# Performance work log

Hardware: AMD Instinct MI355X
Metric: run time of the kernel (lower is better)

The kernel has to match this reference:

```python
"""One inference step of a hybrid decoder trunk (RetNet retention || HGRN2 gated linear recurrence, gated merge, SwiGLU FFN).

Each layer:  h = RMSNorm(x);  one combined input projection h @ w_in whose columns are partitioned into
  retention q,k (RET_HEADS x RET_DK), v and swish gate (RET_HEADS x RET_DV),
  HGRN2 query, forget logits (HG_HEADS x HG_DK), input and output gate (HG_HEADS x HG_DV),
  two per-channel merge-gate logits (D_MODEL each).
  Retention (rotary q/k, per-head decay gamma_h = 1 - 2^(-5-h), chunkwise recurrent form) -> per-head RMSNorm -> swish gate -> w_ret_out (to D_MODEL).
  HGRN2 (f = lb + (1-lb) sigmoid(z), S_t = diag(f_t) S_{t-1} + (1-f_t) i_t^T, o_t = S_t^T q_t, chunkwise form) -> per-head RMSNorm -> swish gate -> w_hgrn_out (to D_MODEL).
  merged = sigmoid(g_a) * y_ret + sigmoid(g_b) * y_hgrn;  x = x + merged @ w_out
  x = x + SwiGLU(RMSNorm(x));  final RMSNorm after the trunk.

Inputs:
  x_prompt   (BATCH, SEQ, D_MODEL)          new sequences, positions 0..SEQ-1
  x_sample   (DEC_BATCH, DEC_SEQ, D_MODEL)  new tokens at positions PAST_LEN..PAST_LEN+DEC_SEQ-1
  state_ret  (DEPTH, DEC_BATCH, RET_HEADS, RET_DK, RET_DV)  retention state after PAST_LEN tokens
  state_hgrn (DEPTH, DEC_BATCH, HG_HEADS, HG_DK, HG_DV)     HGRN2 state after PAST_LEN tokens
  weights stacked along a leading DEPTH axis.
Outputs (tuple):
  y_prompt          (BATCH, SEQ, D_MODEL)
  y_sample          (DEC_BATCH, DEC_SEQ, D_MODEL)
  state_ret_prompt  (DEPTH, BATCH, RET_HEADS, RET_DK, RET_DV)
  state_hgrn_prompt (DEPTH, BATCH, HG_HEADS, HG_DK, HG_DV)
  state_ret_sample  (DEPTH, DEC_BATCH, RET_HEADS, RET_DK, RET_DV)
  state_hgrn_sample (DEPTH, DEC_BATCH, HG_HEADS, HG_DK, HG_DV)
"""
import math
import jax, jax.numpy as jnp
from jax import lax
import numpy as np

D_MODEL = 2048
BATCH = 4
SEQ = 2048
DEPTH = 1
DEC_BATCH = 128
DEC_SEQ = 1
PAST_LEN = 16384

RET_HEADS = 8
RET_DK = 128
RET_DV = 256
RET_QK = RET_HEADS * RET_DK
RET_V = RET_HEADS * RET_DV
RET_CHUNK = 128
ROPE_BASE = 10000.0
HG_HEADS = 8
HG_DK = 128
HG_DV = 128
HG_K = HG_HEADS * HG_DK
HG_V = HG_HEADS * HG_DV
HG_CHUNK = 16
D_FF = -(-8 * D_MODEL // (3 * 256)) * 256
EPS = 1e-6

IN_SIZES = [RET_QK, RET_QK, RET_V, RET_V, HG_K, HG_K, HG_V, HG_V, D_MODEL, D_MODEL]
IN_TOTAL = int(sum(IN_SIZES))
IN_OFFSETS = [int(o) for o in np.cumsum(IN_SIZES)[:-1]]


def rms_norm(x, g):
    xf = x.astype(jnp.float32)
    y = xf * lax.rsqrt(jnp.mean(xf * xf, axis=-1, keepdims=True) + EPS)
    return (y * g.astype(jnp.float32)).astype(x.dtype)


def head_rms(o):
    return o * lax.rsqrt(jnp.mean(o * o, axis=-1, keepdims=True) + EPS)


def to_heads(a, n_heads):
    B, T, _ = a.shape
    return a.reshape(B, T, n_heads, -1).transpose(0, 2, 1, 3).astype(jnp.float32)


def from_heads(a):
    B, H, T, d = a.shape
    return a.transpose(0, 2, 1, 3).reshape(B, T, H * d)


def rotary(x, pos):
    half = x.shape[-1] // 2
    inv_freq = ROPE_BASE ** (-jnp.arange(half, dtype=jnp.float32) / half)
    ang = pos.astype(jnp.float32)[:, None] * inv_freq[None, :]
    cos, sin = jnp.cos(ang), jnp.sin(ang)
    x1, x2 = x[..., :half], x[..., half:]
    return jnp.concatenate([x1 * cos - x2 * sin, x2 * cos + x1 * sin], axis=-1)


def split_chunks(a, n_chunks, c):
    B, H, T, d = a.shape
    return a.reshape(B, H, n_chunks, c, d).transpose(2, 0, 1, 3, 4)


def merge_chunks(a):
    N, B, H, C, d = a.shape
    return a.transpose(1, 2, 0, 3, 4).reshape(B, H, N * C, d)


def retention_chunkwise(q, k, v, s0, log_gamma):
    '''o_n = sum_{m<=n} gamma^(n-m) (q_n . k_m) v_m + carried state; q,k (B,H,T,dk), v (B,H,T,dv), s0 (B,H,dk,dv).'''
    B, H, T, _ = q.shape
    C = math.gcd(T, RET_CHUNK)
    N = T // C
    idx = jnp.arange(C, dtype=jnp.float32)
    diff = idx[:, None] - idx[None, :]
    lg = log_gamma[:, None, None]
    decay_mask = jnp.where(diff >= 0, jnp.exp(jnp.maximum(diff, 0.0) * lg), 0.0)
    q_decay = jnp.exp((idx + 1.0)[None, :] * log_gamma[:, None])[..., None]
    k_decay = jnp.exp((C - 1.0 - idx)[None, :] * log_gamma[:, None])[..., None]
    chunk_decay = jnp.exp(C * log_gamma)[:, None, None]

    def step(S, blk):
        qc, kc, vc = blk
        scores = jnp.einsum('bhnd,bhmd->bhnm', qc, kc) * decay_mask
        o = (jnp.einsum('bhnm,bhme->bhne', scores, vc)
             + jnp.einsum('bhnd,bhde->bhne', qc * q_decay, S))
        S = chunk_decay * S + jnp.einsum('bhmd,bhme->bhde', kc * k_decay, vc)
        return S, o

    S, o = lax.scan(step, s0, (split_chunks(q, N, C), split_chunks(k, N, C), split_chunks(v, N, C)))
    return merge_chunks(o), S


def hgrn2_chunkwise(q, k, logf, v, s0):
    '''S_t = diag(f_t) S_{t-1} + k_t^T v_t, o_t = S_t^T q_t; q,k,logf (B,H,T,dk), v (B,H,T,dv), s0 (B,H,dk,dv).'''
    B, H, T, _ = q.shape
    C = math.gcd(T, HG_CHUNK)
    N = T // C
    pos = jnp.arange(C)
    causal = (pos[:, None] >= pos[None, :])[:, :, None]

    def step(S, blk):
        qc, kc, lfc, vc = blk
        b = jnp.cumsum(lfc, axis=-2)
        rel = jnp.where(causal, b[:, :, :, None, :] - b[:, :, None, :, :], -jnp.inf)
        A = jnp.einsum('bhnd,bhmd,bhnmd->bhnm', qc, kc, jnp.exp(rel))
        o = (jnp.einsum('bhnm,bhme->bhne', A, vc)
             + jnp.einsum('bhnd,bhde->bhne', qc * jnp.exp(b), S))
        b_last = b[:, :, -1:, :]
        S = (jnp.exp(b_last[:, :, 0, :])[..., None] * S
             + jnp.einsum('bhmd,bhme->bhde', kc * jnp.exp(b_last - b), vc))
        return S, o

    blocks = (split_chunks(q, N, C), split_chunks(k, N, C), split_chunks(logf, N, C), split_chunks(v, N, C))
    S, o = lax.scan(step, s0, blocks)
    return merge_chunks(o), S


def decoder_layer(x, pos, s_ret, s_hg, lb, w_in, w_ret_out, w_hgrn_out, w_out,
                  norm_mix, norm_ffn, hgrn_norm, w_ffn_in, w_ffn_out):
    h = rms_norm(x, norm_mix)
    proj = h @ w_in
    rq, rk, rv, rg, hq, hf, hi, hg, ga, gb = jnp.split(proj, IN_OFFSETS, axis=-1)

    log_gamma = jnp.log(1.0 - 2.0 ** (-5.0 - jnp.arange(RET_HEADS, dtype=jnp.float32)))
    q = rotary(to_heads(rq, RET_HEADS), pos)
    k = rotary(to_heads(rk, RET_HEADS), pos) * (RET_DK ** -0.5)
    v = to_heads(rv, RET_HEADS)
    o_r, s_ret_new = retention_chunkwise(q, k, v, s_ret.astype(jnp.float32), log_gamma)
    o_r = from_heads(head_rms(o_r)) * jax.nn.silu(rg.astype(jnp.float32))
    y_a = o_r.astype(x.dtype) @ w_ret_out

    lbh = lb.reshape(HG_HEADS, 1, HG_DK)
    z = to_heads(hf, HG_HEADS)
    logf = jnp.logaddexp(jnp.log(lbh), jnp.log1p(-lbh) + jax.nn.log_sigmoid(z))
    k_in = (1.0 - lbh) * jax.nn.sigmoid(-z)
    qh = jax.nn.silu(to_heads(hq, HG_HEADS))
    o_h, s_hg_new = hgrn2_chunkwise(qh, k_in, logf, to_heads(hi, HG_HEADS), s_hg.astype(jnp.float32))
    o_h = head_rms(o_h) * hgrn_norm.astype(jnp.float32)
    o_h = from_heads(o_h) * jax.nn.silu(hg.astype(jnp.float32))
    y_b = o_h.astype(x.dtype) @ w_hgrn_out

    merged = jax.nn.sigmoid(ga) * y_a + jax.nn.sigmoid(gb) * y_b
    x = x + merged @ w_out

    h2 = rms_norm(x, norm_ffn)
    g, u = jnp.split(h2 @ w_ffn_in, [D_FF], axis=-1)
    x = x + (jax.nn.silu(g) * u) @ w_ffn_out
    return x, s_ret_new, s_hg_new


def setup_inputs(seed: int = 0) -> dict:
    key = jax.random.key(seed)
    ks = jax.random.split(key, 16)
    f32 = jnp.float32
    nrm = lambda k, shape, s: (jax.random.normal(k, shape, f32) * s)
    return {
        'x_prompt': nrm(ks[0], (BATCH, SEQ, D_MODEL), 1.0),
        'x_sample': nrm(ks[1], (DEC_BATCH, DEC_SEQ, D_MODEL), 1.0),
        'state_ret': nrm(ks[2], (DEPTH, DEC_BATCH, RET_HEADS, RET_DK, RET_DV), 0.5),
        'state_hgrn': nrm(ks[3], (DEPTH, DEC_BATCH, HG_HEADS, HG_DK, HG_DV), 0.5),
        'w_in': nrm(ks[4], (DEPTH, D_MODEL, IN_TOTAL), D_MODEL ** -0.5),
        'w_ret_out': nrm(ks[5], (DEPTH, RET_V, D_MODEL), RET_V ** -0.5),
        'w_hgrn_out': nrm(ks[6], (DEPTH, HG_V, D_MODEL), HG_V ** -0.5),
        'w_out': nrm(ks[7], (DEPTH, D_MODEL, D_MODEL), D_MODEL ** -0.5),
        'norm_mix': 1.0 + nrm(ks[8], (DEPTH, D_MODEL), 0.02),
        'norm_ffn': 1.0 + nrm(ks[9], (DEPTH, D_MODEL), 0.02),
        'hgrn_norm': 1.0 + nrm(ks[10], (DEPTH, HG_DV), 0.02),
        'hgrn_lb_logits': nrm(ks[11], (DEPTH + 1, HG_K), 0.5),
        'w_ffn_in': nrm(ks[12], (DEPTH, D_MODEL, 2 * D_FF), D_MODEL ** -0.5),
        'w_ffn_out': nrm(ks[13], (DEPTH, D_FF, D_MODEL), D_FF ** -0.5),
        'norm_final': 1.0 + nrm(ks[14], (D_MODEL,), 0.02),
    }


def reference(x_prompt, x_sample, state_ret, state_hgrn, w_in, w_ret_out, w_hgrn_out, w_out,
              norm_mix, norm_ffn, hgrn_norm, hgrn_lb_logits, w_ffn_in, w_ffn_out, norm_final):
    lower_bounds = jnp.cumsum(jax.nn.softmax(hgrn_lb_logits.astype(jnp.float32), axis=0), axis=0)

    pos_prompt = jnp.arange(x_prompt.shape[1])
    pos_sample = PAST_LEN + jnp.arange(x_sample.shape[1])
    b_prompt = x_prompt.shape[0]

    xp, xs = x_prompt, x_sample
    ret_p, hg_p, ret_s, hg_s = [], [], [], []
    for l in range(DEPTH):
        lw = (w_in[l], w_ret_out[l], w_hgrn_out[l], w_out[l], norm_mix[l], norm_ffn[l],
              hgrn_norm[l], w_ffn_in[l], w_ffn_out[l])
        zr = jnp.zeros((b_prompt, RET_HEADS, RET_DK, RET_DV), jnp.float32)
        zh = jnp.zeros((b_prompt, HG_HEADS, HG_DK, HG_DV), jnp.float32)
        xp, sr, sh = decoder_layer(xp, pos_prompt, zr, zh, lower_bounds[l], *lw)
        ret_p.append(sr.astype(state_ret.dtype))
        hg_p.append(sh.astype(state_hgrn.dtype))
        xs, sr, sh = decoder_layer(xs, pos_sample, state_ret[l], state_hgrn[l], lower_bounds[l], *lw)
        ret_s.append(sr.astype(state_ret.dtype))
        hg_s.append(sh.astype(state_hgrn.dtype))

    y_prompt = rms_norm(xp, norm_final)
    y_sample = rms_norm(xs, norm_final)
    return (y_prompt, y_sample, jnp.stack(ret_p), jnp.stack(hg_p), jnp.stack(ret_s), jnp.stack(hg_s))
```

## Files before the change

### kernel.hip

```cpp
#include <hip/hip_runtime.h>
#include <cstdio>
#include <cstdint>
constexpr int DMODEL = 2048, MROWS = 8320, MPAD = 8448, NIN = 14336, DFF = 5632, NWAVES = 8;
constexpr float EPS = 1e-6f;
constexpr size_t MiB = 1u << 20;
constexpr size_t WS_CTL = 0, CTL_ZERO_BYTES = 1 * MiB;
constexpr size_t WS_WRO = 1 * MiB, WS_WHO = 9 * MiB, WS_WOUT = 13 * MiB, WS_WFI = 21 * MiB, WS_WFO = 65 * MiB, WS_WIN = 87 * MiB;
constexpr size_t WS_XB = 143 * MiB;
constexpr size_t WS_Q = 176 * MiB, WS_K = WS_Q + 8448ull * 1024 * 2, WS_V = 209 * MiB, WS_RG = 242 * MiB, WS_HQ = 275 * MiB, WS_LOGF = WS_HQ + 8448ull * 1024 * 2;
constexpr size_t WS_HI = WS_LOGF + 8448ull * 1024 * 4, WS_HG = WS_HI + 8448ull * 1024 * 2, WS_GA = WS_HG + 8448ull * 1024 * 2, WS_GB = WS_GA + 8448ull * 2048 * 2;
constexpr size_t WS_KVLOC = WS_GB + 8448ull * 2048 * 2;
constexpr size_t WS_HSLOC = WS_KVLOC + 64 * MiB;
constexpr size_t WS_OH = WS_HSLOC + 32 * MiB;
constexpr size_t WS_MISC = WS_OH + 8448ull * 1024 * 2;
constexpr size_t WS_RR1 = WS_MISC, WS_COS = WS_RR1 + 64 * 1024, WS_SIN = WS_COS + 2049 * 64 * 4 + 256, WS_LB = WS_SIN + 2049 * 64 * 4 + 256, WS_BTOT = WS_LB + 4096, WS_END = WS_BTOT + 512 * 128 * 4;
constexpr size_t WS_OR = WS_XB;
constexpr size_t WS_SRT = WS_WIN, WS_SHT = WS_WIN + 32 * MiB;
constexpr size_t WS_YT = WS_KVLOC;
constexpr size_t WS_MG = WS_Q;
constexpr size_t WS_X1B = WS_V;
constexpr size_t WS_ACT = WS_RG;
static_assert(WS_GB + 8448ull * 2048 * 2 == WS_KVLOC && WS_K + 8448ull * 1024 * 2 == WS_V && WS_V + 8448ull * 2048 * 2 == WS_RG && WS_RG + 8448ull * 2048 * 2 == WS_HQ, "map");
static_assert(WS_YT + 8448ull * 2048 * 4 <= WS_OH && WS_ACT + 8448ull * 5632 * 2 <= WS_GA && WS_END <= 541 * MiB, "map2");
constexpr int CW_BAR = 4096;
// ... 387 lines not shown
        GAS unsigned long long* o8 = (GAS unsigned long long*)(XB + (size_t)m * 2048) + F.lane;
        if (m < MROWS) {
            const float* xrow = m < 8192 ? A.in[0] + (size_t)m * 2048 : A.in[1] + (size_t)(m - 8192) * 2048;
            const GAS f32x4* xr = (const GAS f32x4*)xrow + F.lane;
            f32x4 v[8]; float s = 0.f;
#pragma unroll
            for (int j = 0; j < 8; ++j) { v[j] = xr[64 * j]; s += (v[j].x * v[j].x + v[j].y * v[j].y) + (v[j].z * v[j].z + v[j].w * v[j].w); }
            const float rr = 1.0f / sqrtf(wave_sum(s) * (1.0f / 2048.0f) + EPS);
#pragma unroll
            for (int j = 0; j < 8; ++j) o8[64 * j] = (unsigned long long)pk2(v[j].x * rr, v[j].y * rr) | ((unsigned long long)pk2(v[j].z * rr, v[j].w * rr) << 32);
        } else {
#pragma unroll
            for (int j = 0; j < 8; ++j) o8[64 * j] = 0ull;
        }
    }
    { float* COS = (float*)(ws + WS_COS); float* SIN = (float*)(ws + WS_SIN);
      for (int i = (F.vcu * NWAVES + F.wave) * 64 + F.lane; i < 2049 * 64; i += F.G * NWAVES * 64) { const int p = i >> 6, j = i & 63; const int pos = p < 2048 ? p : 16384;
          const float inv = powf(10000.0f, -(float)j / 64.0f); const float ang = (float)pos * inv; float sn, cs; sincosf(ang, &sn, &cs); COS[i] = cs; SIN[i] = sn; } }
    { float* LB = (float*)(ws + WS_LB); const int i = (F.vcu * NWAVES + F.wave) * 64 + F.lane; if (i < 1024) { const float l0 = A.in[11][i], l1 = A.in[11][1024 + i]; LB[i] = 1.0f / (1.0f + expf(l1 - l0)); } }
}
typedef short bf16x4v __attribute__((ext_vector_type(4)));
#define MFMA16(a, b, c) __builtin_amdgcn_mfma_f32_16x16x32_bf16((a), (b), (c), 0, 0, 0)
constexpr int TP = 136;
constexpr size_t OUT_YS = 8192ull * 2048, OUT_SRP = 8320ull * 2048, OUT_SHP = OUT_SRP + 4ull * 8 * 128 * 256, OUT_SRS = OUT_SHP + 4ull * 8 * 128 * 128, OUT_SHS = OUT_SRS + 128ull * 8 * 128 * 256;
__device__ __forceinline__ int tsw(int r, int m) { return r * TP + ((r >> 3) << 3) + m; }
__device__ __forceinline__ int tsw64(int r, int m) { return r * 72 + ((r >> 3) << 3) + m; }
constexpr int TSZ128 = 128 * TP + 128, TSZ64R = 64 * TP + 64, TSZ32R = 32 * TP + 32, TSZ256 = 256 * TP + 256, TSZ64T = 128 * 72 + 128;
__device__ __forceinline__ float lg2gamma(int h) { return log2f(1.0f - exp2f(-5.0f - (float)h)); }
__device__ __forceinline__ float bfe(const v4u& w, int j) { const unsigned x = w[j >> 1]; return __uint_as_float((j & 1) ? (x & 0xffff0000u) : (x << 16)); }
__device__ __forceinline__ bf16x8 pack_f8(const float* v) { v4u w; w.x = pk2(v[0], v[1]); w.y = pk2(v[2], v[3]); w.z = pk2(v[4], v[5]); w.w = pk2(v[6], v[7]); return __builtin_bit_cast(bf16x8, w); }

__device__ __forceinline__ void p2_ret_unit(Frame& F, int u) {
    unsigned char* ws = F.ws;
    const int es = u & 3, h = (u >> 2) & 7, b = u >> 5;
    const int w = F.wave, l15 = F.lane & 15, g = F.lane >> 4, et = w & 3, dh = w >> 2;
    LAS bf16* KT = (LAS bf16*)F.lds; LAS bf16* VT = KT + TSZ128;
    const bf16* Kg = (const bf16*)(ws + WS_K); const bf16* Vg = (const bf16*)(ws + WS_V);
    const float* COS = (const float*)(ws + WS_COS); const float* SIN = (const float*)(ws + WS_SIN);
    const float lg = lg2gamma(h), cd = exp2f(128.0f * lg);
    const int dc = F.tid & 7, m0 = F.tid >> 3;
    v4u ka[2], kb[2], va[2]; f32x4 cc[2][2], sn[2][2];
#define P2R_LOAD(c) do { _Pragma("unroll") for (int _i = 0; _i < 2; ++_i) { const int _m = m0 + 64 * _i, _r = b * 2048 + (c) * 128 + _m, _pos = (c) * 128 + _m, _d0 = 8 * dc; \
        const bf16* _kp = Kg + (size_t)_r * 1024 + h * 128 + _d0; ka[_i] = *(const v4u*)_kp; kb[_i] = *(const v4u*)(_kp + 64); va[_i] = *(const v4u*)(Vg + (size_t)_r * 2048 + h * 256 + 64 * es + _d0); \
        cc[_i][0] = *(const f32x4*)(COS + _pos * 64 + _d0); cc[_i][1] = *(const f32x4*)(COS + _pos * 64 + _d0 + 4); sn[_i][0] = *(const f32x4*)(SIN + _pos * 64 + _d0); sn[_i][1] = *(const f32x4*)(SIN + _pos * 64 + _d0 + 4); } } while (0)
    f32x4 S[4];
#pragma unroll
    for (int j = 0; j < 4; ++j) S[j] = (f32x4){0.f, 0.f, 0.f, 0.f};
    const float dec2[2] = {exp2f((float)(127 - m0) * lg), exp2f((float)(63 - m0) * lg)};
    P2R_LOAD(0);
    for (int c = 0; c < 16; ++c) {
        __syncthreads();
#pragma unroll
        for (int i = 0; i < 2; ++i) { const int m = m0 + 64 * i; const float dec = dec2[i];
            LAS bf16* k1 = KT + tsw(8 * dc, m); LAS bf16* k2 = KT + tsw(64 + 8 * dc, m); LAS bf16* vt = VT + tsw(8 * dc, m);
#pragma unroll
            for (int j = 0; j < 8; ++j) { const float x1 = bfe(ka[i], j), x2 = bfe(kb[i], j), cj = cc[i][j >> 2][j & 3], sj = sn[i][j >> 2][j & 3];
                k1[j * TP] = (bf16)f2bf((x1 * cj - x2 * sj) * dec); k2[j * TP] = (bf16)f2bf((x2 * cj + x1 * sj) * dec);
                vt[j * TP] = (bf16)((va[i][j >> 1] >> (16 * (j & 1))) & 0xffffu); } }
        if (c + 1 < 16) P2R_LOAD(c + 1);
        __syncthreads();
        f32x4 kv[4];
#pragma unroll
        for (int j = 0; j < 4; ++j) kv[j] = (f32x4){0.f, 0.f, 0.f, 0.f};
#pragma unroll
        for (int ks = 0; ks < 4; ++ks) { const bf16x8 bfr = *(const LAS bf16x8*)&VT[tsw(16 * et + l15, 32 * ks + 8 * g)];
#pragma unroll
            for (int j = 0; j < 4; ++j) { const bf16x8 af = *(const LAS bf16x8*)&KT[tsw(16 * (4 * dh + j) + l15, 32 * ks + 8 * g)]; kv[j] = MFMA16(af, bfr, kv[j]); } }
        bf16* st = (bf16*)(ws + WS_SRT) + ((size_t)((b * 8 + h) * 16 + c) * 256 + 64 * es + 16 * et + l15) * 128 + 64 * dh + 4 * g;
#pragma unroll
        for (int j = 0; j < 4; ++j) { v2u p; p.x = pk2(S[j][0], S[j][1]); p.y = pk2(S[j][2], S[j][3]); *(v2u*)(st + 16 * j) = p; S[j] = S[j] * cd + kv[j]; }
    }
#undef P2R_LOAD
    float* fo = F.out + OUT_SRP + ((size_t)(b * 8 + h) * 128 + 64 * dh + 4 * g) * 256 + 64 * es + 16 * et + l15;
#pragma unroll
    for (int j = 0; j < 4; ++j)
#pragma unroll
        for (int reg = 0; reg < 4; ++reg) fo[(size_t)(16 * j + reg) * 256] = S[j][reg];
}
__device__ __forceinline__ void p2_hg_unit(Frame& F, int u) {
    unsigned char* ws = F.ws;
    const int es = u & 3, h = (u >> 2) & 7, b = u >> 5;
    const int w = F.wave, l15 = F.lane & 15, g = F.lane >> 4, et = w & 1, dp = w >> 1;
    LAS bf16* KT = (LAS bf16*)F.lds; LAS bf16* VT = KT + TSZ128; LAS float* LQ = (LAS float*)(VT + TSZ32R); LAS float* BT = LQ + 4 * 128;
    const float* Z = (const float*)(ws + WS_LOGF); const bf16* HI = (const bf16*)(ws + WS_HI);
    const int d = F.tid & 127, q = F.tid >> 7; const float oml = 1.0f - ((const float*)(ws + WS_LB))[h * 128 + d];
    float z[32]; v4u va;
#define P2H_LOAD(sc) do { const int _r0 = b * 2048 + (sc) * 128; _Pragma("unroll") for (int _i = 0; _i < 32; ++_i) z[_i] = Z[(size_t)(_r0 + 32 * q + _i) * 1024 + h * 128 + d]; \
        va = *(const v4u*)(HI + (size_t)(_r0 + (F.tid >> 2)) * 1024 + h * 128 + 32 * es + 8 * (F.tid & 3)); } while (0)
    f32x4 S[2]; S[0] = (f32x4){0.f, 0.f, 0.f, 0.f}; S[1] = (f32x4){0.f, 0.f, 0.f, 0.f};
    P2H_LOAD(0);
    for (int sc = 0; sc < 16; ++sc) {
        float lf[32], kin[32]; float L = 0.f;
#pragma unroll
        for (int i = 0; i < 32; ++i) { kin[i] = oml * __builtin_amdgcn_rcpf(1.0f + __expf(z[i])); lf[i] = __logf(1.0f - kin[i]); L += lf[i]; }
        __syncthreads();
        LQ[q * 128 + d] = L;
#pragma unroll
        for (int j = 0; j < 8; ++j) VT[tsw(8 * (F.tid & 3), F.tid >> 2) + j * TP] = (bf16)((va[j >> 1] >> (16 * (j & 1))) & 0xffffu);
        if (sc + 1 < 16) P2H_LOAD(sc + 1);
        __syncthreads();
        float run = 0.f;
#pragma unroll
        for (int q2 = 1; q2 < 4; ++q2) if (q2 > q) run += LQ[q2 * 128 + d];
#pragma unroll
        for (int blk = 3; blk >= 0; --blk) { float v[8];
#pragma unroll
            for (int jj = 7; jj >= 0; --jj) { const int i = 8 * blk + jj; v[jj] = kin[i] * __expf(run); run += lf[i]; }
            *(LAS bf16x8*)&KT[tsw(d, 32 * q + 8 * blk)] = pack_f8(v); }
        if (q == 0) BT[d] = run;
        __syncthreads();
        f32x4 hs[2]; hs[0] = (f32x4){0.f, 0.f, 0.f, 0.f}; hs[1] = (f32x4){0.f, 0.f, 0.f, 0.f};
#pragma unroll
        for (int ks = 0; ks < 4; ++ks) { const bf16x8 bfr = *(const LAS bf16x8*)&VT[tsw(16 * et + l15, 32 * ks + 8 * g)];
#pragma unroll
            for (int j = 0; j < 2; ++j) { const bf16x8 af = *(const LAS bf16x8*)&KT[tsw(16 * (2 * dp + j) + l15, 32 * ks + 8 * g)]; hs[j] = MFMA16(af, bfr, hs[j]); } }
        bf16* st = (bf16*)(ws + WS_SHT) + ((size_t)((b * 8 + h) * 16 + sc) * 128 + 32 * es + 16 * et + l15) * 128 + 32 * dp + 4 * g;
#pragma unroll
        for (int j = 0; j < 2; ++j) { v2u p; p.x = pk2(S[j][0], S[j][1]); p.y = pk2(S[j][2], S[j][3]); *(v2u*)(st + 16 * j) = p;
            const f32x4 bt = *(const LAS f32x4*)&BT[16 * (2 * dp + j) + 4 * g];
#pragma unroll
            for (int reg = 0; reg < 4; ++reg) S[j][reg] = S[j][reg] * __expf(bt[reg]) + hs[j][reg]; }
    }
#undef P2H_LOAD
    float* fo = F.out + OUT_SHP + ((size_t)(b * 8 + h) * 128 + 32 * dp + 4 * g) * 128 + 32 * es + 16 * et + l15;
#pragma unroll
    for (int j = 0; j < 2; ++j)
#pragma unroll
        for (int reg = 0; reg < 4; ++reg) fo[(size_t)(16 * j + reg) * 128] = S[j][reg];
}
__device__ __forceinline__ void p2_sret_all(Frame& F, const Args& A) {
    unsigned char* ws = F.ws;
    LAS float* qs = (LAS float*)F.lds; LAS float* ks = qs + 128; LAS float* vs = ks + 128; LAS float* ored = vs + 256;
    const bf16* Q = (const bf16*)(ws + WS_Q); const bf16* K = (const bf16*)(ws + WS_K); const bf16* V = (const bf16*)(ws + WS_V);
    const int e4 = F.tid & 63, dq = F.tid >> 6;
    int it = F.vcu; if (it >= 1024) return;
    f32x4 s[16];
    { const float* Sin = A.in[2] + (size_t)it * 128 * 256;
#pragma unroll
      for (int i = 0; i < 16; ++i) s[i] = *(const f32x4*)(Sin + (size_t)(16 * dq + i) * 256 + 4 * e4); }
    for (; it < 1024; it += F.G) {
        const int h = it & 7, b = it >> 3, r = 8192 + b;
        __syncthreads();
        if (F.tid < 64) { const int d = F.tid; const float cs = ((const float*)(ws + WS_COS))[2048 * 64 + d], sn = ((const float*)(ws + WS_SIN))[2048 * 64 + d];
            const float q1 = bf2f(Q[(size_t)r * 1024 + h * 128 + d]), q2 = bf2f(Q[(size_t)r * 1024 + h * 128 + 64 + d]), k1 = bf2f(K[(size_t)r * 1024 + h * 128 + d]), k2 = bf2f(K[(size_t)r * 1024 + h * 128 + 64 + d]);
            qs[d] = q1 * cs - q2 * sn; qs[d + 64] = q2 * cs + q1 * sn; ks[d] = k1 * cs - k2 * sn; ks[d + 64] = k2 * cs + k1 * sn; }
        else if (F.tid >= 256) { const int e = F.tid - 256; vs[e] = bf2f(V[(size_t)r * 2048 + h * 256 + e]); }
        __syncthreads();
        const float gam = 1.0f - exp2f(-5.0f - (float)h);
        float* Sout = F.out + OUT_SRS + (size_t)it * 128 * 256;
        const f32x4 v4 = *(const LAS f32x4*)&vs[4 * e4]; f32x4 o = (f32x4){0.f, 0.f, 0.f, 0.f};
#pragma unroll
        for (int i = 0; i < 16; ++i) { const int d = 16 * dq + i; s[i] = s[i] * gam + v4 * ks[d]; *(f32x4*)(Sout + (size_t)d * 256 + 4 * e4) = s[i]; o += s[i] * qs[d]; }
        *(LAS f32x4*)&ored[dq * 256 + 4 * e4] = o;
        if (it + F.G < 1024) { const float* Sin = A.in[2] + (size_t)(it + F.G) * 128 * 256;
#pragma unroll
            for (int i = 0; i < 16; ++i) s[i] = *(const f32x4*)(Sin + (size_t)(16 * dq + i) * 256 + 4 * e4); }
        __syncthreads();
        if (F.wave == 0) { float oo[4]; float ss = 0.f;
#pragma unroll
            for (int k = 0; k < 4; ++k) { const int e = F.lane + 64 * k; float t = 0.f;
#pragma unroll
                for (int j = 0; j < 8; ++j) t += ored[j * 256 + e];
                oo[k] = t; ss += t * t; }
            const float rr = 1.0f / sqrtf(wave_sum(ss) * (1.0f / 256.0f) + EPS);
            const bf16* RG = (const bf16*)(ws + WS_RG); bf16* OR = (bf16*)(ws + WS_OR);
#pragma unroll
            for (int k = 0; k < 4; ++k) { const size_t ix = (size_t)r * 2048 + h * 256 + F.lane + 64 * k; OR[ix] = (bf16)f2bf(oo[k] * rr * bf2f(RG[ix])); } }
    }
}
__device__ __forceinline__ void p2_shg_all(Frame& F, const Args& A) {
    unsigned char* ws = F.ws;
    LAS float* qs = (LAS float*)F.lds; LAS float* fs = qs + 128; LAS float* kn = fs + 128; LAS float* vs = kn + 128; LAS float* ored = vs + 128;
    const int e4 = F.tid & 31, dq = F.tid >> 5;
    int it = F.vcu; if (it >= 1024) return;
    f32x4 s[8];
    { const float* Sin = A.in[3] + (size_t)it * 128 * 128;
#pragma unroll
      for (int i = 0; i < 8; ++i) s[i] = *(const f32x4*)(Sin + (size_t)(8 * dq + i) * 128 + 4 * e4); }
    for (; it < 1024; it += F.G) {
        const int h = it & 7, b = it >> 3, r = 8192 + b;
        __syncthreads();
        if (F.tid < 128) { const int d = F.tid; const size_t ix = (size_t)r * 1024 + h * 128 + d; const float z = ((const float*)(ws + WS_LOGF))[ix]; const float lb = ((const float*)(ws + WS_LB))[h * 128 + d];
            const float kin = (1.0f - lb) / (1.0f + __expf(z)); kn[d] = kin; fs[d] = 1.0f - kin; qs[d] = bf2f(((const bf16*)(ws + WS_HQ))[ix]); vs[d] = bf2f(((const bf16*)(ws + WS_HI))[ix]); }
        __syncthreads();
        float* Sout = F.out + OUT_SHS + (size_t)it * 128 * 128;
        const f32x4 v4 = *(const LAS f32x4*)&vs[4 * e4]; f32x4 o = (f32x4){0.f, 0.f, 0.f, 0.f};
#pragma unroll
        for (int i = 0; i < 8; ++i) { const int d = 8 * dq + i; s[i] = s[i] * fs[d] + v4 * kn[d]; *(f32x4*)(Sout + (size_t)d * 128 + 4 * e4) = s[i]; o += s[i] * qs[d]; }
        *(LAS f32x4*)&ored[dq * 128 + 4 * e4] = o;
        if (it + F.G < 1024) { const float* Sin = A.in[3] + (size_t)(it + F.G) * 128 * 128;
#pragma unroll
            for (int i = 0; i < 8; ++i) s[i] = *(const f32x4*)(Sin + (size_t)(8 * dq + i) * 128 + 4 * e4); }
        __syncthreads();
        if (F.wave == 0) { float oo[2]; float ss = 0.f;
#pragma unroll
            for (int k = 0; k < 2; ++k) { const int e = F.lane + 64 * k; float t = 0.f;
#pragma unroll
                for (int j = 0; j < 16; ++j) t += ored[j * 128 + e];
                oo[k] = t; ss += t * t; }
            const float rr = 1.0f / sqrtf(wave_sum(ss) * (1.0f / 128.0f) + EPS);
            const bf16* HG = (const bf16*)(ws + WS_HG); bf16* OH = (bf16*)(ws + WS_OH);
#pragma unroll
            for (int k = 0; k < 2; ++k) { const int e = F.lane + 64 * k; const size_t ix = (size_t)r * 1024 + h * 128 + e; OH[ix] = (bf16)f2bf(oo[k] * rr * A.in[10][e] * bf2f(HG[ix])); } }
    }
}
__device__ __forceinline__ void p2_phase(Frame& F, const Args& A) {
#ifndef PROBE_SUB
#define PROBE_SUB -1
#endif
    for (int rep = 0; rep < (PROBE_SUB == 20 ? 2 : 1); ++rep) for (int u = F.vcu; u < 256; u += F.G) { if (u < 128) p2_ret_unit(F, u); else p2_hg_unit(F, u - 128); }
    for (int rep = 0; rep < (PROBE_SUB == 22 ? 2 : 1); ++rep) p2_sret_all(F, A);
    for (int rep = 0; rep < (PROBE_SUB == 23 ? 2 : 1); ++rep) p2_shg_all(F, A);
}
__device__ __forceinline__ void p4_ret_item(Frame& F, int item) {
    unsigned char* ws = F.ws;
    const int c = item & 15, h = (item >> 4) & 7, b = item >> 7, r0 = b * 2048 + c * 128;
    const int w = F.wave, l15 = F.lane & 15, g = F.lane >> 4;
    LAS bf16* KS = (LAS bf16*)F.lds; LAS bf16* VT = KS + 128 * TP;
    const bf16* Qg = (const bf16*)(ws + WS_Q); const bf16* Kg = (const bf16*)(ws + WS_K); const bf16* Vg = (const bf16*)(ws + WS_V);
    const float* COS = (const float*)(ws + WS_COS); const float* SIN = (const float*)(ws + WS_SIN);
    const float lg = lg2gamma(h);
    __syncthreads();
#pragma unroll
    for (int i = 0; i < 2; ++i) { const int u = F.tid + 512 * i, d0 = (u & 7) * 8, m = u >> 3;
        const bf16* kp = Kg + (size_t)(r0 + m) * 1024 + h * 128 + d0; const v4u a = *(const v4u*)kp, bb = *(const v4u*)(kp + 64);
        const int pos = c * 128 + m; const f32x4 c0 = *(const f32x4*)(COS + pos * 64 + d0), c1 = *(const f32x4*)(COS + pos * 64 + d0 + 4), s0 = *(const f32x4*)(SIN + pos * 64 + d0), s1 = *(const f32x4*)(SIN + pos * 64 + d0 + 4);
        float o1[8], o2[8];
#pragma unroll
        for (int j = 0; j < 8; ++j) { const float x1 = bfe(a, j), x2 = bfe(bb, j), cj = j < 4 ? c0[j & 3] : c1[j & 3], sj = j < 4 ? s0[j & 3] : s1[j & 3]; o1[j] = x1 * cj - x2 * sj; o2[j] = x2 * cj + x1 * sj; }
        *(LAS bf16x8*)&KS[m * TP + d0] = pack_f8(o1); *(LAS bf16x8*)&KS[m * TP + 64 + d0] = pack_f8(o2); }
#pragma unroll
    for (int i = 0; i < 8; ++i) { const int u = F.tid + 512 * i, e0 = (u & 31) * 8, m = u >> 5;
        const v4u a = *(const v4u*)(Vg + (size_t)(r0 + m) * 2048 + h * 256 + e0);
        LAS bf16* vt = VT + tsw(e0, m);
#pragma unroll
        for (int j = 0; j < 8; ++j) vt[j * TP] = (bf16)((a[j >> 1] >> (16 * (j & 1))) & 0xffffu); }
    bf16x8 qf[4];
    { const int n = 16 * w + l15, pos = c * 128 + n; const bf16* qp = Qg + (size_t)(r0 + n) * 1024 + h * 128 + 8 * g;
      const v4u a0 = *(const v4u*)qp, a1 = *(const v4u*)(qp + 32), a2 = *(const v4u*)(qp + 64), a3 = *(const v4u*)(qp + 96);
      float r0v[8], r1v[8], r2v[8], r3v[8];
#pragma unroll
      for (int hlf = 0; hlf < 2; ++hlf) { const int dd = 32 * hlf + 8 * g;
          const f32x4 c0 = *(const f32x4*)(COS + pos * 64 + dd), c1 = *(const f32x4*)(COS + pos * 64 + dd + 4), s0 = *(const f32x4*)(SIN + pos * 64 + dd), s1 = *(const f32x4*)(SIN + pos * 64 + dd + 4);
#pragma unroll
          for (int j = 0; j < 8; ++j) { const float cj = j < 4 ? c0[j & 3] : c1[j & 3], sj = j < 4 ? s0[j & 3] : s1[j & 3];
// ... 92 lines not shown
#pragma unroll
            for (int ks = 0; ks < 4; ++ks) { const bf16x8 kf = *(const LAS bf16x8*)&KP[(16 * sq + l15) * TP + 32 * ks + 8 * g], qf = *(const LAS bf16x8*)&QP[(16 * sq + l15) * TP + 32 * ks + 8 * g]; at = MFMA16(kf, qf, at); }
            float pv[8];
#pragma unroll
            for (int reg = 0; reg < 4; ++reg) { pv[reg] = (4 * g + reg) <= l15 ? at[reg] : 0.f; pv[4 + reg] = 0.f; }
            const bf16x8 pfr = pack_f8(pv);
            f32x4 o;
            { const bf16x4v lo = *(const LAS bf16x4v*)&VT[tsw64(16 * w + l15, 16 * sq + 4 * g)]; const bf16x8 vf = __builtin_shufflevector(lo, (bf16x4v){0, 0, 0, 0}, 0, 1, 2, 3, 4, 5, 6, 7);
              const f32x4 z4 = {0.f, 0.f, 0.f, 0.f}; o = MFMA16(pfr, vf, z4); }
#pragma unroll
            for (int ks = 0; ks < 4; ++ks) { float sv[8];
#pragma unroll
                for (int jj = 0; jj < 8; ++jj) sv[jj] = S[2 * ks + (jj >> 2)][jj & 3];
                const bf16x8 sf = pack_f8(sv);
                const LAS bf16* qp = &QP[(16 * sq + l15) * TP + 32 * ks + 4 * g]; const bf16x4v lo = *(const LAS bf16x4v*)qp, hi = *(const LAS bf16x4v*)(qp + 16);
                const bf16x8 qf = __builtin_shufflevector(lo, hi, 0, 1, 2, 3, 4, 5, 6, 7); o = MFMA16(qf, sf, o); }
#pragma unroll
            for (int reg = 0; reg < 4; ++reg) OB[(16 * sq + 4 * g + reg) * 132 + 16 * w + l15] = o[reg];
            const bf16x8 vu = g < 2 ? *(const LAS bf16x8*)&VT[tsw64(16 * w + l15, 16 * sq + 8 * g)] : zero8;
#pragma unroll
            for (int dt = 0; dt < 8; ++dt) { const f32x4 ed = *(const LAS f32x4*)&E15[sq * 128 + 16 * dt + 4 * g];
                const bf16x8 kf = g < 2 ? *(const LAS bf16x8*)&KU[(16 * dt + l15) * 72 + 16 * sq + 8 * g] : zero8;
                S[dt] = MFMA16(kf, vu, S[dt] * ed); }
        }
        __syncthreads();
        { const bf16* HG = (const bf16*)(ws + WS_HG); bf16* OH = (bf16*)(ws + WS_OH);
#pragma unroll
          for (int i = 0; i < 8; ++i) { const int t = 8 * w + i; const float v0 = OB[t * 132 + F.lane], v1 = OB[t * 132 + 64 + F.lane];
              const float rr = 1.0f / sqrtf(wave_sum(v0 * v0 + v1 * v1) * (1.0f / 128.0f) + EPS); const size_t ix = (size_t)(rh + t) * 1024 + h * 128 + F.lane;
              OH[ix] = (bf16)f2bf(v0 * rr * A.in[10][F.lane] * bf2f(HG[ix])); OH[ix + 64] = (bf16)f2bf(v1 * rr * A.in[10][64 + F.lane] * bf2f(HG[ix + 64])); } }
    }
}
__device__ __forceinline__ void p4_phase(Frame& F, const Args& A) {
    for (int rep = 0; rep < (PROBE_SUB == 40 ? 2 : 1); ++rep) for (int it = F.vcu; it < 512; it += F.G) p4_ret_item(F, it);
    for (int rep = 0; rep < (PROBE_SUB == 41 ? 2 : 1); ++rep) for (int it = F.vcu; it < 512; it += F.G) p4_hg_item(F, A, it);
}
namespace mini {
using pg8::bf16_t; using pg8::u32x2; using pg8::silu4; using pg8::sigm4; using pg8::pack4; using pg8::unpack4;
constexpr int AP = 136;
template <bool TWO> __device__ __forceinline__ void core(Frame& F, const bf16_t* A, int lda, int K, const bf16_t* bp0, const bf16_t* bp1, f32x4 (&acc0)[8], f32x4 (&acc1)[8]) {
    LAS bf16* AS = (LAS bf16*)F.lds; const int l15 = F.lane & 15, g = F.lane >> 4; const int nch = K >> 7; int cc = F.vcu % nch;
    v4u pre[4]; bf16x8 b0[4], b1[4];
    const int prow = F.tid >> 4, pc = (F.tid & 15) * 8;
#pragma unroll
    for (int i = 0; i < 4; ++i) pre[i] = *(const v4u*)(A + (size_t)(prow + 32 * i) * lda + cc * 128 + pc);
    if (bp0) {
#pragma unroll
        for (int u = 0; u < 4; ++u) { b0[u] = *(const bf16x8*)(bp0 + cc * 128 + 32 * u); if (TWO) b1[u] = *(const bf16x8*)(bp1 + cc * 128 + 32 * u); } }
    __syncthreads();
    for (int c = 0; c < nch; ++c) {
        LAS bf16* buf = AS + (c & 1) * (128 * AP);
#pragma unroll
        for (int i = 0; i < 4; ++i) *(LAS v4u*)&buf[(prow + 32 * i) * AP + pc] = pre[i];
        bf16x8 c0[4], c1[4];
#pragma unroll
        for (int u = 0; u < 4; ++u) { c0[u] = b0[u]; if (TWO) c1[u] = b1[u]; }
        cc = cc + 1 == nch ? 0 : cc + 1;
        if (c + 1 < nch) {
#pragma unroll
            for (int i = 0; i < 4; ++i) pre[i] = *(const v4u*)(A + (size_t)(prow + 32 * i) * lda + cc * 128 + pc);
            if (bp0) {
#pragma unroll
                for (int u = 0; u < 4; ++u) { b0[u] = *(const bf16x8*)(bp0 + cc * 128 + 32 * u); if (TWO) b1[u] = *(const bf16x8*)(bp1 + cc * 128 + 32 * u); } } }
        __syncthreads();
        if (bp0) {
#pragma unroll
            for (int u = 0; u < 4; ++u)
#pragma unroll
// ... 153 lines not shown
```

Before: 1.572 ms.

## Coarsen chunk-state units and split phase-2 workgroups between prompt and decode paths

The prompt-side retention and HGRN2 chunk-state scans now process wider value slices per unit (128 columns instead of 64 for retention, 64 instead of 32 for HGRN2). This halves the unit count and the redundant K/rotary/decay preprocessing repeated per slice. Phase 2 is also split so even workgroups run the chunk-state scans while odd workgroups run the single-token decode state updates concurrently, instead of doing the three stages one after another. Probe repetition macros are removed. The cost is fewer parallel units per stage, which risks load imbalance, plus more registers per wave.

```diff
diff --git a/kernel.hip b/kernel.hip
--- a/kernel.hip
+++ b/kernel.hip
@@ -443,62 +443,70 @@
 
 __device__ __forceinline__ void p2_ret_unit(Frame& F, int u) {
     unsigned char* ws = F.ws;
-    const int es = u & 3, h = (u >> 2) & 7, b = u >> 5;
-    const int w = F.wave, l15 = F.lane & 15, g = F.lane >> 4, et = w & 3, dh = w >> 2;
+    const int es = u & 1, h = (u >> 1) & 7, b = u >> 4;
+    const int w = F.wave, l15 = F.lane & 15, g = F.lane >> 4;
     LAS bf16* KT = (LAS bf16*)F.lds; LAS bf16* VT = KT + TSZ128;
     const bf16* Kg = (const bf16*)(ws + WS_K); const bf16* Vg = (const bf16*)(ws + WS_V);
     const float* COS = (const float*)(ws + WS_COS); const float* SIN = (const float*)(ws + WS_SIN);
     const float lg = lg2gamma(h), cd = exp2f(128.0f * lg);
     const int dc = F.tid & 7, m0 = F.tid >> 3;
-    v4u ka[2], kb[2], va[2]; f32x4 cc[2][2], sn[2][2];
+    const int vc = F.tid & 15, vm0 = F.tid >> 4;
+    v4u ka[2], kb[2], va[4]; f32x4 cc[2][2], sn[2][2];
 #define P2R_LOAD(c) do { _Pragma("unroll") for (int _i = 0; _i < 2; ++_i) { const int _m = m0 + 64 * _i, _r = b * 2048 + (c) * 128 + _m, _pos = (c) * 128 + _m, _d0 = 8 * dc; \
-        const bf16* _kp = Kg + (size_t)_r * 1024 + h * 128 + _d0; ka[_i] = *(const v4u*)_kp; kb[_i] = *(const v4u*)(_kp + 64); va[_i] = *(const v4u*)(Vg + (size_t)_r * 2048 + h * 256 + 64 * es + _d0); \
-        cc[_i][0] = *(const f32x4*)(COS + _pos * 64 + _d0); cc[_i][1] = *(const f32x4*)(COS + _pos * 64 + _d0 + 4); sn[_i][0] = *(const f32x4*)(SIN + _pos * 64 + _d0); sn[_i][1] = *(const f32x4*)(SIN + _pos * 64 + _d0 + 4); } } while (0)
-    f32x4 S[4];
-#pragma unroll
-    for (int j = 0; j < 4; ++j) S[j] = (f32x4){0.f, 0.f, 0.f, 0.f};
+        const bf16* _kp = Kg + (size_t)_r * 1024 + h * 128 + _d0; ka[_i] = *(const v4u*)_kp; kb[_i] = *(const v4u*)(_kp + 64); \
+        cc[_i][0] = *(const f32x4*)(COS + _pos * 64 + _d0); cc[_i][1] = *(const f32x4*)(COS + _pos * 64 + _d0 + 4); sn[_i][0] = *(const f32x4*)(SIN + _pos * 64 + _d0); sn[_i][1] = *(const f32x4*)(SIN + _pos * 64 + _d0 + 4); } \
+        _Pragma("unroll") for (int _i = 0; _i < 4; ++_i) va[_i] = *(const v4u*)(Vg + (size_t)(b * 2048 + (c) * 128 + vm0 + 32 * _i) * 2048 + h * 256 + 128 * es + 8 * vc); } while (0)
+    f32x4 S[8];
+#pragma unroll
+    for (int j = 0; j < 8; ++j) S[j] = (f32x4){0.f, 0.f, 0.f, 0.f};
     const float dec2[2] = {exp2f((float)(127 - m0) * lg), exp2f((float)(63 - m0) * lg)};
     P2R_LOAD(0);
     for (int c = 0; c < 16; ++c) {
         __syncthreads();
 #pragma unroll
         for (int i = 0; i < 2; ++i) { const int m = m0 + 64 * i; const float dec = dec2[i];
-            LAS bf16* k1 = KT + tsw(8 * dc, m); LAS bf16* k2 = KT + tsw(64 + 8 * dc, m); LAS bf16* vt = VT + tsw(8 * dc, m);
+            LAS bf16* k1 = KT + tsw(8 * dc, m); LAS bf16* k2 = KT + tsw(64 + 8 * dc, m);
 #pragma unroll
             for (int j = 0; j < 8; ++j) { const float x1 = bfe(ka[i], j), x2 = bfe(kb[i], j), cj = cc[i][j >> 2][j & 3], sj = sn[i][j >> 2][j & 3];
-                k1[j * TP] = (bf16)f2bf((x1 * cj - x2 * sj) * dec); k2[j * TP] = (bf16)f2bf((x2 * cj + x1 * sj) * dec);
-                vt[j * TP] = (bf16)((va[i][j >> 1] >> (16 * (j & 1))) & 0xffffu); } }
+                k1[j * TP] = (bf16)f2bf((x1 * cj - x2 * sj) * dec); k2[j * TP] = (bf16)f2bf((x2 * cj + x1 * sj) * dec); } }
+#pragma unroll
+        for (int i = 0; i < 4; ++i) { LAS bf16* vt = VT + tsw(8 * vc, vm0 + 32 * i);
+#pragma unroll
+            for (int j = 0; j < 8; ++j) vt[j * TP] = (bf16)((va[i][j >> 1] >> (16 * (j & 1))) & 0xffffu); }
         if (c + 1 < 16) P2R_LOAD(c + 1);
         __syncthreads();
-        f32x4 kv[4];
-#pragma unroll
-        for (int j = 0; j < 4; ++j) kv[j] = (f32x4){0.f, 0.f, 0.f, 0.f};
-#pragma unroll
-        for (int ks = 0; ks < 4; ++ks) { const bf16x8 bfr = *(const LAS bf16x8*)&VT[tsw(16 * et + l15, 32 * ks + 8 * g)];
-#pragma unroll
-            for (int j = 0; j < 4; ++j) { const bf16x8 af = *(const LAS bf16x8*)&KT[tsw(16 * (4 * dh + j) + l15, 32 * ks + 8 * g)]; kv[j] = MFMA16(af, bfr, kv[j]); } }
-        bf16* st = (bf16*)(ws + WS_SRT) + ((size_t)((b * 8 + h) * 16 + c) * 256 + 64 * es + 16 * et + l15) * 128 + 64 * dh + 4 * g;
-#pragma unroll
-        for (int j = 0; j < 4; ++j) { v2u p; p.x = pk2(S[j][0], S[j][1]); p.y = pk2(S[j][2], S[j][3]); *(v2u*)(st + 16 * j) = p; S[j] = S[j] * cd + kv[j]; }
+        f32x4 kv[8];
+#pragma unroll
+        for (int j = 0; j < 8; ++j) kv[j] = (f32x4){0.f, 0.f, 0.f, 0.f};
+#pragma unroll
+        for (int ks = 0; ks < 4; ++ks) { const bf16x8 bfr = *(const LAS bf16x8*)&VT[tsw(16 * w + l15, 32 * ks + 8 * g)];
+#pragma unroll
+            for (int j = 0; j < 8; ++j) { const bf16x8 af = *(const LAS bf16x8*)&KT[tsw(16 * j + l15, 32 * ks + 8 * g)]; kv[j] = MFMA16(af, bfr, kv[j]); } }
+        bf16* st = (bf16*)(ws + WS_SRT) + ((size_t)((b * 8 + h) * 16 + c) * 256 + 128 * es + 16 * w + l15) * 128 + 4 * g;
+#pragma unroll
+        for (int j = 0; j < 8; ++j) { v2u p; p.x = pk2(S[j][0], S[j][1]); p.y = pk2(S[j][2], S[j][3]); *(v2u*)(st + 16 * j) = p; S[j] = S[j] * cd + kv[j]; }
     }
 #undef P2R_LOAD
-    float* fo = F.out + OUT_SRP + ((size_t)(b * 8 + h) * 128 + 64 * dh + 4 * g) * 256 + 64 * es + 16 * et + l15;
-#pragma unroll
-    for (int j = 0; j < 4; ++j)
+    float* fo = F.out + OUT_SRP + ((size_t)(b * 8 + h) * 128 + 4 * g) * 256 + 128 * es + 16 * w + l15;
+#pragma unroll
+    for (int j = 0; j < 8; ++j)
 #pragma unroll
         for (int reg = 0; reg < 4; ++reg) fo[(size_t)(16 * j + reg) * 256] = S[j][reg];
 }
 __device__ __forceinline__ void p2_hg_unit(Frame& F, int u) {
     unsigned char* ws = F.ws;
-    const int es = u & 3, h = (u >> 2) & 7, b = u >> 5;
-    const int w = F.wave, l15 = F.lane & 15, g = F.lane >> 4, et = w & 1, dp = w >> 1;
-    LAS bf16* KT = (LAS bf16*)F.lds; LAS bf16* VT = KT + TSZ128; LAS float* LQ = (LAS float*)(VT + TSZ32R); LAS float* BT = LQ + 4 * 128;
+    const int es = u & 1, h = (u >> 1) & 7, b = u >> 4;
+    const int w = F.wave, l15 = F.lane & 15, g = F.lane >> 4, et = w & 3, dh = w >> 2;
+    LAS bf16* KT = (LAS bf16*)F.lds; LAS bf16* VT = KT + TSZ128; LAS float* LQ = (LAS float*)(VT + TSZ64R); LAS float* BT = LQ + 4 * 128;
     const float* Z = (const float*)(ws + WS_LOGF); const bf16* HI = (const bf16*)(ws + WS_HI);
     const int d = F.tid & 127, q = F.tid >> 7; const float oml = 1.0f - ((const float*)(ws + WS_LB))[h * 128 + d];
-    float z[32]; v4u va;
+    const int vc = F.tid & 7, vm0 = F.tid >> 3;
+    float z[32]; v4u va[2];
 #define P2H_LOAD(sc) do { const int _r0 = b * 2048 + (sc) * 128; _Pragma("unroll") for (int _i = 0; _i < 32; ++_i) z[_i] = Z[(size_t)(_r0 + 32 * q + _i) * 1024 + h * 128 + d]; \
-        va = *(const v4u*)(HI + (size_t)(_r0 + (F.tid >> 2)) * 1024 + h * 128 + 32 * es + 8 * (F.tid & 3)); } while (0)
-    f32x4 S[2]; S[0] = (f32x4){0.f, 0.f, 0.f, 0.f}; S[1] = (f32x4){0.f, 0.f, 0.f, 0.f};
+        _Pragma("unroll") for (int _i = 0; _i < 2; ++_i) va[_i] = *(const v4u*)(HI + (size_t)(_r0 + vm0 + 64 * _i) * 1024 + h * 128 + 64 * es + 8 * vc); } while (0)
+    f32x4 S[4];
+#pragma unroll
+    for (int j = 0; j < 4; ++j) S[j] = (f32x4){0.f, 0.f, 0.f, 0.f};
     P2H_LOAD(0);
     for (int sc = 0; sc < 16; ++sc) {
         float lf[32], kin[32]; float L = 0.f;
@@ -507,7 +515,9 @@
         __syncthreads();
         LQ[q * 128 + d] = L;
 #pragma unroll
-        for (int j = 0; j < 8; ++j) VT[tsw(8 * (F.tid & 3), F.tid >> 2) + j * TP] = (bf16)((va[j >> 1] >> (16 * (j & 1))) & 0xffffu);
+        for (int i = 0; i < 2; ++i) { LAS bf16* vt = VT + tsw(8 * vc, vm0 + 64 * i);
+#pragma unroll
+            for (int j = 0; j < 8; ++j) vt[j * TP] = (bf16)((va[i][j >> 1] >> (16 * (j & 1))) & 0xffffu); }
         if (sc + 1 < 16) P2H_LOAD(sc + 1);
         __syncthreads();
         float run = 0.f;
@@ -520,36 +530,38 @@
             *(LAS bf16x8*)&KT[tsw(d, 32 * q + 8 * blk)] = pack_f8(v); }
         if (q == 0) BT[d] = run;
         __syncthreads();
-        f32x4 hs[2]; hs[0] = (f32x4){0.f, 0.f, 0.f, 0.f}; hs[1] = (f32x4){0.f, 0.f, 0.f, 0.f};
+        f32x4 hs[4];
+#pragma unroll
+        for (int j = 0; j < 4; ++j) hs[j] = (f32x4){0.f, 0.f, 0.f, 0.f};
 #pragma unroll
         for (int ks = 0; ks < 4; ++ks) { const bf16x8 bfr = *(const LAS bf16x8*)&VT[tsw(16 * et + l15, 32 * ks + 8 * g)];
 #pragma unroll
-            for (int j = 0; j < 2; ++j) { const bf16x8 af = *(const LAS bf16x8*)&KT[tsw(16 * (2 * dp + j) + l15, 32 * ks + 8 * g)]; hs[j] = MFMA16(af, bfr, hs[j]); } }
-        bf16* st = (bf16*)(ws + WS_SHT) + ((size_t)((b * 8 + h) * 16 + sc) * 128 + 32 * es + 16 * et + l15) * 128 + 32 * dp + 4 * g;
-#pragma unroll
-        for (int j = 0; j < 2; ++j) { v2u p; p.x = pk2(S[j][0], S[j][1]); p.y = pk2(S[j][2], S[j][3]); *(v2u*)(st + 16 * j) = p;
-            const f32x4 bt = *(const LAS f32x4*)&BT[16 * (2 * dp + j) + 4 * g];
+            for (int j = 0; j < 4; ++j) { const bf16x8 af = *(const LAS bf16x8*)&KT[tsw(16 * (4 * dh + j) + l15, 32 * ks + 8 * g)]; hs[j] = MFMA16(af, bfr, hs[j]); } }
+        bf16* st = (bf16*)(ws + WS_SHT) + ((size_t)((b * 8 + h) * 16 + sc) * 128 + 64 * es + 16 * et + l15) * 128 + 64 * dh + 4 * g;
+#pragma unroll
+        for (int j = 0; j < 4; ++j) { v2u p; p.x = pk2(S[j][0], S[j][1]); p.y = pk2(S[j][2], S[j][3]); *(v2u*)(st + 16 * j) = p;
+            const f32x4 bt = *(const LAS f32x4*)&BT[16 * (4 * dh + j) + 4 * g];
 #pragma unroll
             for (int reg = 0; reg < 4; ++reg) S[j][reg] = S[j][reg] * __expf(bt[reg]) + hs[j][reg]; }
     }
 #undef P2H_LOAD
-    float* fo = F.out + OUT_SHP + ((size_t)(b * 8 + h) * 128 + 32 * dp + 4 * g) * 128 + 32 * es + 16 * et + l15;
-#pragma unroll
-    for (int j = 0; j < 2; ++j)
+    float* fo = F.out + OUT_SHP + ((size_t)(b * 8 + h) * 128 + 64 * dh + 4 * g) * 128 + 64 * es + 16 * et + l15;
+#pragma unroll
+    for (int j = 0; j < 4; ++j)
 #pragma unroll
         for (int reg = 0; reg < 4; ++reg) fo[(size_t)(16 * j + reg) * 128] = S[j][reg];
 }
-__device__ __forceinline__ void p2_sret_all(Frame& F, const Args& A) {
+__device__ __forceinline__ void p2_sret_all(Frame& F, const Args& A, int first, int stride) {
     unsigned char* ws = F.ws;
     LAS float* qs = (LAS float*)F.lds; LAS float* ks = qs + 128; LAS float* vs = ks + 128; LAS float* ored = vs + 256;
     const bf16* Q = (const bf16*)(ws + WS_Q); const bf16* K = (const bf16*)(ws + WS_K); const bf16* V = (const bf16*)(ws + WS_V);
     const int e4 = F.tid & 63, dq = F.tid >> 6;
-    int it = F.vcu; if (it >= 1024) return;
+    int it = first; if (it >= 1024) return;
     f32x4 s[16];
     { const float* Sin = A.in[2] + (size_t)it * 128 * 256;
 #pragma unroll
       for (int i = 0; i < 16; ++i) s[i] = *(const f32x4*)(Sin + (size_t)(16 * dq + i) * 256 + 4 * e4); }
-    for (; it < 1024; it += F.G) {
+    for (; it < 1024; it += stride) {
         const int h = it & 7, b = it >> 3, r = 8192 + b;
         __syncthreads();
         if (F.tid < 64) { const int d = F.tid; const float cs = ((const float*)(ws + WS_COS))[2048 * 64 + d], sn = ((const float*)(ws + WS_SIN))[2048 * 64 + d];
@@ -563,7 +575,7 @@
 #pragma unroll
         for (int i = 0; i < 16; ++i) { const int d = 16 * dq + i; s[i] = s[i] * gam + v4 * ks[d]; *(f32x4*)(Sout + (size_t)d * 256 + 4 * e4) = s[i]; o += s[i] * qs[d]; }
         *(LAS f32x4*)&ored[dq * 256 + 4 * e4] = o;
-        if (it + F.G < 1024) { const float* Sin = A.in[2] + (size_t)(it + F.G) * 128 * 256;
+        if (it + stride < 1024) { const float* Sin = A.in[2] + (size_t)(it + stride) * 128 * 256;
 #pragma unroll
             for (int i = 0; i < 16; ++i) s[i] = *(const f32x4*)(Sin + (size_t)(16 * dq + i) * 256 + 4 * e4); }
         __syncthreads();
@@ -579,16 +591,16 @@
             for (int k = 0; k < 4; ++k) { const size_t ix = (size_t)r * 2048 + h * 256 + F.lane + 64 * k; OR[ix] = (bf16)f2bf(oo[k] * rr * bf2f(RG[ix])); } }
     }
 }
-__device__ __forceinline__ void p2_shg_all(Frame& F, const Args& A) {
+__device__ __forceinline__ void p2_shg_all(Frame& F, const Args& A, int first, int stride) {
     unsigned char* ws = F.ws;
     LAS float* qs = (LAS float*)F.lds; LAS float* fs = qs + 128; LAS float* kn = fs + 128; LAS float* vs = kn + 128; LAS float* ored = vs + 128;
     const int e4 = F.tid & 31, dq = F.tid >> 5;
-    int it = F.vcu; if (it >= 1024) return;
+    int it = first; if (it >= 1024) return;
     f32x4 s[8];
     { const float* Sin = A.in[3] + (size_t)it * 128 * 128;
 #pragma unroll
       for (int i = 0; i < 8; ++i) s[i] = *(const f32x4*)(Sin + (size_t)(8 * dq + i) * 128 + 4 * e4); }
-    for (; it < 1024; it += F.G) {
+    for (; it < 1024; it += stride) {
         const int h = it & 7, b = it >> 3, r = 8192 + b;
         __syncthreads();
         if (F.tid < 128) { const int d = F.tid; const size_t ix = (size_t)r * 1024 + h * 128 + d; const float z = ((const float*)(ws + WS_LOGF))[ix]; const float lb = ((const float*)(ws + WS_LB))[h * 128 + d];
@@ -599,7 +611,7 @@
 #pragma unroll
         for (int i = 0; i < 8; ++i) { const int d = 8 * dq + i; s[i] = s[i] * fs[d] + v4 * kn[d]; *(f32x4*)(Sout + (size_t)d * 128 + 4 * e4) = s[i]; o += s[i] * qs[d]; }
         *(LAS f32x4*)&ored[dq * 128 + 4 * e4] = o;
-        if (it + F.G < 1024) { const float* Sin = A.in[3] + (size_t)(it + F.G) * 128 * 128;
+        if (it + stride < 1024) { const float* Sin = A.in[3] + (size_t)(it + stride) * 128 * 128;
 #pragma unroll
             for (int i = 0; i < 8; ++i) s[i] = *(const f32x4*)(Sin + (size_t)(8 * dq + i) * 128 + 4 * e4); }
         __syncthreads();
@@ -616,12 +628,12 @@
     }
 }
 __device__ __forceinline__ void p2_phase(Frame& F, const Args& A) {
-#ifndef PROBE_SUB
-#define PROBE_SUB -1
-#endif
-    for (int rep = 0; rep < (PROBE_SUB == 20 ? 2 : 1); ++rep) for (int u = F.vcu; u < 256; u += F.G) { if (u < 128) p2_ret_unit(F, u); else p2_hg_unit(F, u - 128); }
-    for (int rep = 0; rep < (PROBE_SUB == 22 ? 2 : 1); ++rep) p2_sret_all(F, A);
-    for (int rep = 0; rep < (PROBE_SUB == 23 ? 2 : 1); ++rep) p2_shg_all(F, A);
+    const int half = F.G >> 1;
+    if (half == 0 || (F.vcu & 1) == 0) { const int stride = half ? half : 1;
+        for (int u = F.vcu >> 1; u < 64; u += stride) p2_ret_unit(F, u);
+        for (int u = (F.vcu >> 1) - 64; u < 64; u += stride) if (u >= 0) p2_hg_unit(F, u); }
+    if (half == 0 || (F.vcu & 1) == 1) { const int first = half ? (F.vcu >> 1) : 0, stride = half ? half : 1;
+        p2_sret_all(F, A, first, stride); p2_shg_all(F, A, first, stride); }
 }
 __device__ __forceinline__ void p4_ret_item(Frame& F, int item) {
     unsigned char* ws = F.ws;
@@ -780,8 +792,8 @@
     }
 }
 __device__ __forceinline__ void p4_phase(Frame& F, const Args& A) {
-    for (int rep = 0; rep < (PROBE_SUB == 40 ? 2 : 1); ++rep) for (int it = F.vcu; it < 512; it += F.G) p4_ret_item(F, it);
-    for (int rep = 0; rep < (PROBE_SUB == 41 ? 2 : 1); ++rep) for (int it = F.vcu; it < 512; it += F.G) p4_hg_item(F, A, it);
+    for (int it = F.vcu; it < 512; it += F.G) p4_ret_item(F, it);
+    for (int it = F.vcu; it < 512; it += F.G) p4_hg_item(F, A, it);
 }
 namespace mini {
 using pg8::bf16_t; using pg8::u32x2; using pg8::silu4; using pg8::sigm4; using pg8::pack4; using pg8::unpack4;
```

Measured after the change: 1.550 ms. No clear change (-1.4%).
